# Performance work log

Hardware: AMD Instinct MI355X
Metric: run time of the kernel (lower is better)

The kernel has to match this reference:

```python
import math
import jax
import jax.numpy as jnp
from jax import lax
import numpy as np

D_MODEL = 2048
BATCH = 4
SEQ = 2048
DEPTH = 2

CTX_LEN = 256
GRID_W = 64
EPS = 1e-6
N_BRANCH = 3

POOL_WINDOWS = (2, 4, 8, 16)
POOL_WIDTH = D_MODEL // 2
POOL_GROUP = POOL_WIDTH // len(POOL_WINDOWS)

DIFF_HEADS = 8
DIFF_HEAD_DIM = 64
DIFF_VDIM = 2 * DIFF_HEAD_DIM
DIFF_WIDTH = DIFF_HEADS * DIFF_VDIM
ROPE_THETA = 10000.0
Q_BLOCK = 128

GLA_HEADS = 4
GLA_DV = D_MODEL // 2 // GLA_HEADS
GLA_DK = GLA_DV // 2
GLA_KW = GLA_HEADS * GLA_DK
GLA_VW = GLA_HEADS * GLA_DV
GLA_RANK = 16
GLA_NORMALIZER = 16.0
GLA_CHUNK = 64

IN_SIZES = (POOL_WIDTH, POOL_WIDTH,
            DIFF_WIDTH, DIFF_WIDTH, DIFF_WIDTH, DIFF_WIDTH,
            GLA_KW, GLA_KW, GLA_VW, GLA_VW,
            GLA_RANK, GLA_RANK,
            N_BRANCH * D_MODEL)
D_IN = sum(IN_SIZES)


def split_in(z):
    idx = np.cumsum(IN_SIZES)[:-1].tolist()
    return jnp.split(z, idx, axis=-1)


def rms_norm(x, gain):
    xf = x.astype(jnp.float32)
    y = xf * lax.rsqrt(jnp.mean(xf * xf, axis=-1, keepdims=True) + EPS)
    return (y * gain.astype(jnp.float32)).astype(x.dtype)


def axial_rope(rows, cols):
    n_freq = DIFF_HEAD_DIM // 4
    inv = ROPE_THETA ** (-jnp.arange(n_freq, dtype=jnp.float32) / n_freq)
    ang = jnp.concatenate([rows.astype(jnp.float32)[:, None] * inv,
                           cols.astype(jnp.float32)[:, None] * inv], axis=-1)
    return jnp.cos(ang), jnp.sin(ang)


def apply_rope(t, cos, sin):
    half = DIFF_HEAD_DIM // 2
    tf = t.astype(jnp.float32)
    t1, t2 = tf[..., :half], tf[..., half:]
    cs = cos[None, :, None, None, :]
    sn = sin[None, :, None, None, :]
    return jnp.concatenate([t1 * cs - t2 * sn, t2 * cs + t1 * sn], axis=-1).astype(t.dtype)


def pool_mix(u, w_grp, scale):
    B, L, _ = u.shape
    uf = u.astype(jnp.float32)
    cs = jnp.concatenate([jnp.zeros_like(uf[:, :1]), jnp.cumsum(uf, axis=1)], axis=1)
    t = jnp.arange(L)
    groups = []
    for gi, w in enumerate(POOL_WINDOWS):
        sl = slice(gi * POOL_GROUP, (gi + 1) * POOL_GROUP)
        hi = jnp.clip(t + w // 2, 0, L)
        lo = jnp.clip(t - w // 2, 0, L)
        cnt = (hi - lo).astype(jnp.float32)[None, :, None]
        mean = (cs[:, hi, sl] - cs[:, lo, sl]) / cnt
        groups.append(mean - uf[:, :, sl])
    d = jnp.stack(groups, axis=2)
    y = jnp.einsum('blgc,gcd->blgd', d, w_grp.astype(jnp.float32)).reshape(B, L, POOL_WIDTH)
    return (y * scale.astype(jnp.float32)).astype(u.dtype)


def diff_attend(q, k, v, lam):
    s = jnp.einsum('bqhjd,bkhjd->bhjqk', q, k).astype(jnp.float32) * DIFF_HEAD_DIM ** -0.5
    p = jax.nn.softmax(s, axis=-1)
    a = p[:, :, 0] - lam * p[:, :, 1]
    return jnp.einsum('bhqk,bkhe->bqhe', a.astype(v.dtype), v)


def diff_post(o, subln, lambda_init):
    B, L = o.shape[:2]
    return (rms_norm(o, subln) * (1.0 - lambda_init)).reshape(B, L, DIFF_WIDTH)


def gla_log_decay(lr, w2, b):
    return jax.nn.log_sigmoid((lr @ w2 + b).astype(jnp.float32)) / GLA_NORMALIZER


def gla_chunk_scan(q, k, v, g, s0):
    B, L, H, _ = q.shape
    n = L // GLA_CHUNK
    C = GLA_CHUNK

    def chunks(t):
        return jnp.moveaxis(t.reshape(B, n, C, H, t.shape[-1]), 1, 0)

    lower = jnp.tril(jnp.ones((C, C), dtype=bool))[None, :, :, None, None]

    def step(s, inp):
        qc, kc, vc, gc = inp
        b = jnp.cumsum(gc, axis=1)
        o = jnp.einsum('bthk,bhkv->bthv', qc * jnp.exp(b), s)
        rel = jnp.exp(jnp.where(lower, b[:, :, None] - b[:, None], -jnp.inf))
        att = jnp.einsum('bthk,btshk,bshk->bhts', qc, rel, kc)
        o = o + jnp.einsum('bhts,bshv->bthv', att, vc)
        b_last = b[:, -1]
        s = s * jnp.exp(b_last)[..., None] + jnp.einsum(
            'bshk,bshv->bhkv', kc * jnp.exp(b_last[:, None] - b), vc)
        return s, o

    s, o = lax.scan(step, s0, (chunks(q), chunks(k), chunks(v), chunks(g)))
    return jnp.moveaxis(o, 0, 1).reshape(B, L, H, v.shape[-1]), s


def gla_final_state(k, v, g):
    b = jnp.cumsum(g, axis=1)
    return jnp.einsum('blhk,blhv->bhkv', k * jnp.exp(b[:, -1:] - b), v)


def gla_post(o, gain, gate):
    B, L = o.shape[:2]
    return rms_norm(o, gain).reshape(B, L, GLA_VW).astype(gate.dtype) * jax.nn.silu(gate)


def flip(t):
    return jnp.flip(t, axis=1)


def merge_branches(pool_o, diff_o, gla_o, mg, wbp, wbd, wbg, w_out):
    gp, gd, gg = jnp.split(jax.nn.sigmoid(mg), N_BRANCH, axis=-1)
    y = gp * (pool_o @ wbp) + gd * (diff_o @ wbd) + gg * (gla_o @ wbg)
    return y @ w_out


def hybrid_layer(x, ctx, c, c_ctx, cos, sin, norm_g, w_ada, b_ada, w_in, pool_w, pool_scale,
                 q_norm, k_norm, lam_q1, lam_k1, lam_q2, lam_k2, subln,
                 wgf, bgf, wgb, bgb, gla_norm, wbp, wbd, wbg, w_out,
                 lambda_init, need_ctx_out):
    B, L, _ = x.shape
    Lc = ctx.shape[1]
    shift, scale, gate = jnp.split(jax.nn.silu(c) @ w_ada + b_ada, 3, axis=-1)
    shift_c, scale_c, gate_c = jnp.split(jax.nn.silu(c_ctx) @ w_ada + b_ada, 3, axis=-1)
    h = rms_norm(x, norm_g) * (1.0 + scale[:, None]) + shift[:, None]
    hc = rms_norm(ctx, norm_g) * (1.0 + scale_c) + shift_c
    (pu, pg, dq, dk, dv, dg, gq, gk, gv, gg, glf, glb, mg) = split_in(h @ w_in)
    (pu_c, pg_c, dq_c, dk_c, dv_c, dg_c, gq_c, gk_c, gv_c, gg_c, glf_c, glb_c, mg_c) = split_in(hc @ w_in)

    pool_l = pool_mix(pu, pool_w, pool_scale) * jax.nn.silu(pg)

    def qk_heads(t, gain):
        return rms_norm(t.reshape(t.shape[0], t.shape[1], DIFF_HEADS, 2, DIFF_HEAD_DIM), gain)

    lam = (jnp.exp(jnp.sum(lam_q1.astype(jnp.float32) * lam_k1.astype(jnp.float32)))
           - jnp.exp(jnp.sum(lam_q2.astype(jnp.float32) * lam_k2.astype(jnp.float32)))
           + lambda_init)
    q_l = apply_rope(qk_heads(dq, q_norm), cos, sin)
    k_l = apply_rope(qk_heads(dk, k_norm), cos, sin)
    v_l = dv.reshape(B, L, DIFF_HEADS, DIFF_VDIM)
    k_c = qk_heads(dk_c, k_norm)
    v_c = dv_c.reshape(B, Lc, DIFF_HEADS, DIFF_VDIM)
    k_all = jnp.concatenate([k_c, k_l], axis=1)
    v_all = jnp.concatenate([v_c, v_l], axis=1)
    nb = L // Q_BLOCK
    qb = jnp.swapaxes(q_l.reshape(B, nb, Q_BLOCK, DIFF_HEADS, 2, DIFF_HEAD_DIM), 0, 1)
    o_l = lax.map(lambda qq: diff_attend(qq, k_all, v_all, lam), qb)
    o_l = jnp.swapaxes(o_l, 0, 1).reshape(B, L, DIFF_HEADS, DIFF_VDIM)
    diff_l = diff_post(o_l, subln, lambda_init) * jax.nn.silu(dg)

    def gla_inputs(tq, tk, tv, tlf, tlb):
        n = tq.shape[1]
        q_ = (tq.astype(jnp.float32) * GLA_DK ** -0.5).reshape(B, n, GLA_HEADS, GLA_DK)
        k_ = tk.astype(jnp.float32).reshape(B, n, GLA_HEADS, GLA_DK)
        v_ = tv.astype(jnp.float32).reshape(B, n, GLA_HEADS, GLA_DV)
        gf_ = gla_log_decay(tlf, wgf, bgf).reshape(B, n, GLA_HEADS, GLA_DK)
        gb_ = gla_log_decay(tlb, wgb, bgb).reshape(B, n, GLA_HEADS, GLA_DK)
        return q_, k_, v_, gf_, gb_

    ql, kl, vl, gfl, gbl = gla_inputs(gq, gk, gv, glf, glb)
    qc, kc, vc, gfc, gbc = gla_inputs(gq_c, gk_c, gv_c, glf_c, glb_c)
    s0 = jnp.zeros((B, GLA_HEADS, GLA_DK, GLA_DV), jnp.float32)
    if need_ctx_out:
        oc_f, s_f = gla_chunk_scan(qc, kc, vc, gfc, s0)
        oc_b, s_b = gla_chunk_scan(flip(qc), flip(kc), flip(vc), flip(gbc), s0)
        gla_c = gla_post(oc_f + flip(oc_b), gla_norm, gg_c)
    else:
        s_f = gla_final_state(kc, vc, gfc)
        s_b = gla_final_state(flip(kc), flip(vc), flip(gbc))
    ol_f, _ = gla_chunk_scan(ql, kl, vl, gfl, s_f)
    ol_b, _ = gla_chunk_scan(flip(ql), flip(kl), flip(vl), flip(gbl), s_b)
    gla_l = gla_post(ol_f + flip(ol_b), gla_norm, gg)

    x_new = x + gate[:, None] * merge_branches(pool_l, diff_l, gla_l, mg, wbp, wbd, wbg, w_out)
    if need_ctx_out:
        pool_c = pool_mix(pu_c, pool_w, pool_scale) * jax.nn.silu(pg_c)
        q_c = qk_heads(dq_c, q_norm)
        o_c = diff_attend(q_c, k_c, v_c, lam)
        diff_c = diff_post(o_c, subln, lambda_init) * jax.nn.silu(dg_c)
        ctx_new = ctx + gate_c * merge_branches(pool_c, diff_c, gla_c, mg_c, wbp, wbd, wbg, w_out)
    else:
        ctx_new = ctx
    return x_new, ctx_new


def setup_inputs(seed: int = 0) -> dict:
    key = jax.random.key(seed)
    ks = jax.random.split(key, 32)
    D = D_MODEL
    NL = DEPTH

    def nrm(k, shape, s):
        return jax.random.normal(k, shape, jnp.float32) * s

    return {
        "x": nrm(ks[0], (BATCH, SEQ, D), 1.0),
        "c": nrm(ks[1], (BATCH, D), 1.0),
        "ctx": nrm(ks[2], (BATCH, CTX_LEN, D), 1.0),
        "c_ctx": nrm(ks[3], (D,), 1.0),
        "norm_g": 1.0 + nrm(ks[4], (NL, D), 0.02),
        "w_ada": nrm(ks[5], (NL, D, 3 * D), 0.5 * D ** -0.5),
        "b_ada": nrm(ks[6], (NL, 3 * D), 0.01),
        "w_in": nrm(ks[7], (NL, D, D_IN), D ** -0.5),
        "pool_w": nrm(ks[8], (NL, len(POOL_WINDOWS), POOL_GROUP, POOL_GROUP), POOL_GROUP ** -0.5),
        "pool_scale": 1.0 + nrm(ks[9], (NL, POOL_WIDTH), 0.02),
        "diff_q_norm": 1.0 + nrm(ks[10], (NL, DIFF_HEAD_DIM), 0.02),
        "diff_k_norm": 1.0 + nrm(ks[11], (NL, DIFF_HEAD_DIM), 0.02),
        "diff_lam_q1": nrm(ks[12], (NL, DIFF_HEAD_DIM), 0.1),
        "diff_lam_k1": nrm(ks[13], (NL, DIFF_HEAD_DIM), 0.1),
        "diff_lam_q2": nrm(ks[14], (NL, DIFF_HEAD_DIM), 0.1),
        "diff_lam_k2": nrm(ks[15], (NL, DIFF_HEAD_DIM), 0.1),
        "diff_subln": 1.0 + nrm(ks[16], (NL, DIFF_VDIM), 0.02),
        "gla_w_gate_f": nrm(ks[17], (NL, GLA_RANK, GLA_KW), GLA_RANK ** -0.5),
        "gla_b_gate_f": nrm(ks[18], (NL, GLA_KW), 0.01),
        "gla_w_gate_b": nrm(ks[19], (NL, GLA_RANK, GLA_KW), GLA_RANK ** -0.5),
        "gla_b_gate_b": nrm(ks[20], (NL, GLA_KW), 0.01),
        "gla_norm": 1.0 + nrm(ks[21], (NL, GLA_DV), 0.02),
        "w_branch_pool": nrm(ks[22], (NL, POOL_WIDTH, D), POOL_WIDTH ** -0.5),
        "w_branch_diff": nrm(ks[23], (NL, DIFF_WIDTH, D), DIFF_WIDTH ** -0.5),
        "w_branch_gla": nrm(ks[24], (NL, GLA_VW, D), GLA_VW ** -0.5),
        "w_out": nrm(ks[25], (NL, D, D), D ** -0.5),
    }


def reference(x, c, ctx, c_ctx, norm_g, w_ada, b_ada, w_in, pool_w, pool_scale,
              diff_q_norm, diff_k_norm, diff_lam_q1, diff_lam_k1, diff_lam_q2, diff_lam_k2,
              diff_subln, gla_w_gate_f, gla_b_gate_f, gla_w_gate_b, gla_b_gate_b, gla_norm,
              w_branch_pool, w_branch_diff, w_branch_gla, w_out):
    L = x.shape[1]
# ... rest of the reference not shown
```

## Files before the change

kernel.hip:

```cpp
#include <hip/hip_runtime.h>
#include <hip/hip_cooperative_groups.h>
#include <cstdio>
#include <cstdint>
namespace cg = cooperative_groups;

#ifndef MK_N_LAUNCHES
#define MK_N_LAUNCHES 1
#endif

#define LAS __attribute__((address_space(3)))
typedef unsigned short bf16_t;
typedef short bf16x8 __attribute__((ext_vector_type(8)));
typedef float f32x4 __attribute__((ext_vector_type(4)));
typedef float f32x16 __attribute__((ext_vector_type(16)));
typedef unsigned u32x4 __attribute__((ext_vector_type(4)));
typedef unsigned u32x2 __attribute__((ext_vector_type(2)));

constexpr int DM = 2048, NB = 4, SEQ = 2048, LC = 256, ML = NB * SEQ, MC = NB * LC, MT = ML + MC;
constexpr int DIN = 15392, NZ = 15616;
constexpr int ZC_PU = 0, ZC_PG = 1024, ZC_DQ = 2048, ZC_DK = 3072, ZC_DV = 4096, ZC_DG = 5120, ZC_GQ = 6144, ZC_GK = 6656, ZC_GV = 7168, ZC_GG = 8192, ZC_LR = 9216, ZC_MG = 9472;
constexpr int LK = LC + SEQ;
constexpr float EPS = 1e-6f, LOG2E = 1.4426950408889634f;
constexpr int NPH = 15;

// ... 283 lines not shown
                    else { u32x4 w; w.x = cvt_pk_bf16(r0[0], r0[1]); w.y = cvt_pk_bf16(r0[2], r0[3]); w.z = cvt_pk_bf16(r1[0], r1[1]); w.w = cvt_pk_bf16(r1[2], r1[3]);
                        *(u32x4*)(y + (size_t)row * DM + col) = w; }
                    __builtin_amdgcn_sched_barrier(0);
                }
    }
};
struct EpiMerge3 {
    static constexpr bool PERM = true, AFTER_DRAIN = false;
    bf16_t* y; const bf16_t* zg;
    __device__ __forceinline__ void operator()(f32x4 (&acc)[2][2][4][2], const Unit& u, int wr, int wc, int fr, int fq) const {
        const int row0 = u.pm * BM + wr * 64 + fr, col0 = u.pn * BM + wc * 32 + 8 * fq;
#pragma unroll
        for (int ai = 0; ai < 2; ++ai)
#pragma unroll
            for (int m = 0; m < 4; ++m)
#pragma unroll
                for (int bj = 0; bj < 2; ++bj) {
                    const int row = row0 + ai * HALF + m * 16, col = col0 + bj * HALF;
                    const bf16_t* zp = zg + (size_t)row * NZ + col + u.seg * 2048;
                    float ga[8]; unpack8(*(const u32x4*)zp, ga);
                    if (u.seg < 2) {
                        float gb[8]; unpack8(*(const u32x4*)(zp + 2048), gb);
#pragma unroll
                        for (int e = 0; e < 8; ++e) { const float ea = __expf(-fminf(fmaxf(ga[e], -30.f), 30.f)), eb = __expf(-fminf(fmaxf(gb[e], -30.f), 30.f));
                            const float ratio = (1.f + eb) / (1.f + ea); acc[ai][bj][m][e >> 2][e & 3] *= ratio; }
                    } else {
                        float r[8];
#pragma unroll
                        for (int e = 0; e < 8; ++e) r[e] = acc[ai][bj][m][e >> 2][e & 3] / (1.f + __expf(-fminf(fmaxf(ga[e], -30.f), 30.f)));
                        u32x4 w; w.x = cvt_pk_bf16(r[0], r[1]); w.y = cvt_pk_bf16(r[2], r[3]); w.z = cvt_pk_bf16(r[4], r[5]); w.w = cvt_pk_bf16(r[6], r[7]);
                        *(u32x4*)(y + (size_t)row * DM + col) = w;
                    }
                    __builtin_amdgcn_sched_barrier(0);
                }
    }
};
struct EpiOut {
    static constexpr bool PERM = true, AFTER_DRAIN = false;
    const float* xlat; const float* xctx; float* xnew; const float* mod;
    __device__ __forceinline__ void operator()(const f32x4 (&acc)[2][2][4][2], const Unit& u, int wr, int wc, int fr, int fq) const {
        const int row0 = u.pm * BM + wr * 64 + fr, col0 = u.pn * BM + wc * 32 + 8 * fq;
        const int tile_row = u.pm * BM; const int mr = tile_row < ML ? tile_row / SEQ : 4;
        const float* xo = tile_row < ML ? xlat : (xctx - (size_t)ML * DM);
        const float* gm = mod + mr * 6144 + 4096;
#pragma unroll
        for (int ai = 0; ai < 2; ++ai)
#pragma unroll
            for (int m = 0; m < 4; ++m)
#pragma unroll
                for (int bj = 0; bj < 2; ++bj) {
                    const int row = row0 + ai * HALF + m * 16, col = col0 + bj * HALF;
                    const f32x4 g0 = *(const f32x4*)(gm + col), g1 = *(const f32x4*)(gm + col + 4);
                    const float* xp = xo + (size_t)row * DM + col;
                    const f32x4 r0 = *(const f32x4*)xp + g0 * acc[ai][bj][m][0], r1 = *(const f32x4*)(xp + 4) + g1 * acc[ai][bj][m][1];
                    float* op = xnew + (size_t)row * DM + col;
                    *(f32x4*)op = r0; *(f32x4*)(op + 4) = r1;
                    __builtin_amdgcn_sched_barrier(0);
                }
    }
};
}

struct Args { const float* in[26]; float* out; unsigned char* ws; int ph_lo, ph_hi; };
enum { I_X = 0, I_C, I_CTX, I_CCTX, I_NORMG, I_WADA, I_BADA, I_WIN, I_POOLW, I_POOLS, I_QNORM, I_KNORM, I_LQ1, I_LK1, I_LQ2, I_LK2, I_SUBLN, I_WGF, I_BGF, I_WGB, I_BGB, I_GLAN, I_WBP, I_WBD, I_WBG, I_WOUT };

__device__ __forceinline__ const float* inp(int i) { const float* const volatile __attribute__((address_space(4)))* kp = (const float* const volatile __attribute__((address_space(4)))*)__builtin_amdgcn_kernarg_segment_ptr(); const GAS float* q = (const GAS float*)kp[i]; asm volatile("" : "+s"(q)); return (const float*)q; }
__device__ __forceinline__ float* arg_out() { float* const volatile __attribute__((address_space(4)))* kp = (float* const volatile __attribute__((address_space(4)))*)__builtin_amdgcn_kernarg_segment_ptr(); GAS float* q = (GAS float*)kp[26]; asm volatile("" : "+s"(q)); return (float*)q; }
__device__ __forceinline__ void transpose_item(const float* W, int K, int N, bf16_t* WT, int row_off, LAS float* scr, int kb, int nb, int lane) {
    const int k0 = 64 * kb, n0 = 32 * nb;
    float tv[32];
#pragma unroll
    for (int i = 0; i < 32; ++i) { const int kk = 2 * i + (lane >> 5); tv[i] = __builtin_nontemporal_load(W + (size_t)(k0 + kk) * N + n0 + (lane & 31)); }
#pragma unroll
    for (int i = 0; i < 32; ++i) { const int kk = 2 * i + (lane >> 5); scr[kk * 33 + (lane & 31)] = tv[i]; }
    asm volatile("s_waitcnt lgkmcnt(0)" ::: "memory");
    const int c = lane & 7;
#pragma unroll
    for (int j = 0; j < 4; ++j) { const int n = (lane >> 3) + 8 * j; const LAS float* s = scr + (8 * c) * 33 + n;
        u32x4 o; o.x = cvt_pk_bf16(s[0 * 33], s[1 * 33]); o.y = cvt_pk_bf16(s[2 * 33], s[3 * 33]); o.z = cvt_pk_bf16(s[4 * 33], s[5 * 33]); o.w = cvt_pk_bf16(s[6 * 33], s[7 * 33]);
        *(u32x4*)(WT + (size_t)(row_off + n0 + n) * K + k0 + 8 * c) = o; }
    asm volatile("s_waitcnt lgkmcnt(0)" ::: "memory");
}

__device__ __forceinline__ void phase_p0(const Args& a, LAS unsigned char* lds) {
    const int tid = opaque_tid(), lane = tid & 63, wave = __builtin_amdgcn_readfirstlane(tid >> 6), G = opaque_s(gridDim.x);
    unsigned char* ws = opaque_ptr(a.ws);
    {
        LAS float* sc = (LAS float*)(lds + 69632);
        LAS float* part = (LAS float*)(lds + 69632 + 40960);
        if (BID < 192) {
            for (int i = tid; i < 5 * 2048; i += 512) { const int r = i >> 11, k = i & 2047; const float v = r < 4 ? inp(I_C)[r * 2048 + k] : inp(I_CCTX)[k]; sc[i] = silu_f(v); }
            __syncthreads();
        }
        for (int it = BID; it < 192; it += G) {
            const int l = it / 96, cgp = it % 96, col = cgp * 64 + lane;
            const float* W = inp(I_WADA) + (size_t)l * 2048 * 6144 + col;
            float acc[5] = {0.f, 0.f, 0.f, 0.f, 0.f};
#pragma unroll 32
            for (int kk = 0; kk < 256; ++kk) { const int k = wave * 256 + kk; const float wv = __builtin_nontemporal_load(W + (size_t)k * 6144);
#pragma unroll
                for (int r = 0; r < 5; ++r) acc[r] += sc[r * 2048 + k] * wv; }
#pragma unroll
            for (int r = 0; r < 5; ++r) part[(wave * 5 + r) * 64 + lane] = acc[r];
            __syncthreads();
            if (tid < 320) { const int r = tid >> 6, ln = tid & 63; float s = inp(I_BADA)[l * 6144 + cgp * 64 + ln];
#pragma unroll
                for (int w = 0; w < 8; ++w) s += part[(w * 5 + r) * 64 + ln];
                ((float*)(ws + OFF_MOD))[(l * 5 + r) * 6144 + cgp * 64 + ln] = s; }
            __syncthreads();
        }
    }
    if (BID == G - 1 && wave == 0) {
        for (int l = 0; l < 2; ++l) {
            const float s1 = wave_sum(inp(I_LQ1)[l * 64 + lane] * inp(I_LK1)[l * 64 + lane]);
            const float s2 = wave_sum(inp(I_LQ2)[l * 64 + lane] * inp(I_LK2)[l * 64 + lane]);
            const float mq = wave_max(fabsf(inp(I_QNORM)[l * 64 + lane])), mk = wave_max(fabsf(inp(I_KNORM)[l * 64 + lane]));
            const float lam_init = 0.8f - 0.6f * expf(-0.3f * (float)l);
            if (lane == 0) { float* sp = (float*)(ws + OFF_SCAL) + l * 4; sp[0] = expf(s1) - expf(s2) + lam_init; sp[1] = 8.f * LOG2E * mq * mk; sp[2] = lam_init; sp[3] = 0.f; }
        }
    }
    {
        const int nper = 224 * 2048 * 2 / 16;
        for (int i = BID * 512 + tid; i < 2 * nper; i += G * 512) { const int l = i / nper, j = i % nper;
            *(u32x4*)(ws + OFF_WIN + (size_t)l * SZ_WIN + (size_t)9248 * DM * 2 + (size_t)j * 16) = (u32x4){0u, 0u, 0u, 0u}; }
    }
    {
        LAS float* scr = (LAS float*)(lds + wave * 8704);
        const int gw = BID * 8 + wave, NGW = G * 8;
        constexpr int I_IN = 32 * 481, I_B = 16 * 64, I_O = 32 * 64, I_P = 4 * 32, PER_L = I_IN + 3 * I_B + I_O + I_P;
        for (int it = gw; it < 2 * PER_L; it += NGW) {
            const int l = it / PER_L; int r = it % PER_L;
            if (r < I_IN) { const int kb = r / 481, nb = r % 481;
                transpose_item(inp(I_WIN) + (size_t)l * DM * DIN, DM, DIN, (bf16_t*)(ws + OFF_WIN + (size_t)l * SZ_WIN), nb >= 289 ? 224 : 0, scr, kb, nb, lane); continue; }
            r -= I_IN;
            if (r < 3 * I_B) { const int br = r / I_B, rr = r % I_B; const float* W = (br == 0 ? inp(I_WBP) : br == 1 ? inp(I_WBD) : inp(I_WBG)) + (size_t)l * 1024 * DM;
                transpose_item(W, 1024, DM, (bf16_t*)(ws + OFF_WB + (size_t)l * SZ_WB + (size_t)br * DM * 1024 * 2), 0, scr, rr / 64, rr % 64, lane); continue; }
            r -= 3 * I_B;
            if (r < I_O) { transpose_item(inp(I_WOUT) + (size_t)l * DM * DM, DM, DM, (bf16_t*)(ws + OFF_WOUT + (size_t)l * SZ_WOUT), 0, scr, r / 64, r % 64, lane); continue; }
            r -= I_O;
            { const int g = r / 32, rr = r % 32;
              transpose_item(inp(I_POOLW) + (size_t)(l * 4 + g) * 65536, 256, 256, (bf16_t*)(ws + OFF_POOLT + (size_t)l * SZ_POOLT + (size_t)g * 65536 * 2), 0, scr, rr / 8, rr % 8, lane); }
        }
    }
}

__device__ __forceinline__ void phase_norm(const Args& a, int l) {
    const int tid = opaque_tid(), lane = tid & 63, wave = tid >> 6, G = opaque_s(gridDim.x);
    const int gw = BID * 8 + wave, NGW = G * 8;
    const float* mod = (const float*)(opaque_ptr(a.ws) + OFF_MOD) + (size_t)l * 5 * 6144;
    const float* x1 = (const float*)(opaque_ptr(a.ws) + OFF_X1);
    bf16_t* h = (bf16_t*)(opaque_ptr(a.ws) + OFF_H);
    const float* ng = inp(I_NORMG) + l * DM;
    for (int row = gw; row < MT; row += NGW) {
        const float* src = (l == 0) ? (row < ML ? inp(I_X) + (size_t)row * DM : inp(I_CTX) + (size_t)(row - ML) * DM) : x1 + (size_t)row * DM;
        const int mr = row < ML ? row / SEQ : 4;
        const float* md = mod + mr * 6144;
        f32x4 v[8]; float ss = 0.f;
#pragma unroll
        for (int j = 0; j < 8; ++j) { v[j] = *(const f32x4*)(src + 4 * lane + 256 * j); ss += (v[j][0] * v[j][0] + v[j][1] * v[j][1]) + (v[j][2] * v[j][2] + v[j][3] * v[j][3]); }
        ss = wave_sum(ss);
        const float rstd = rsqrtf(ss * (1.f / DM) + EPS);
#pragma unroll
        for (int j = 0; j < 8; ++j) { const int idx = 4 * lane + 256 * j;
            const f32x4 gg = *(const f32x4*)(ng + idx), sc = *(const f32x4*)(md + 2048 + idx), sh = *(const f32x4*)(md + idx);
            f32x4 o;
#pragma unroll
            for (int e = 0; e < 4; ++e) o[e] = v[j][e] * rstd * gg[e] * (1.f + sc[e]) + sh[e];
            u32x2 w; w.x = cvt_pk_bf16(o[0], o[1]); w.y = cvt_pk_bf16(o[2], o[3]);
            *(u32x2*)(h + (size_t)row * DM + idx) = w; }
    }
}

__device__ __forceinline__ int vt_pos(int key) { const int k = key & 15; return (key & ~15) | (((k >> 2) & 1) << 3) | (k & 3) | (((k >> 3) & 1) << 2); }

__device__ __forceinline__ void phase_prep(const Args& a, int l, LAS unsigned char* lds) {
    const int tid = opaque_tid(), lane = tid & 63, wave = tid >> 6, G = opaque_s(gridDim.x);
    unsigned char* ws = opaque_ptr(a.ws);
    const bf16_t* z = (const bf16_t*)(ws + OFF_Z);
    const bool need_ctx = (l == 0);
    for (int it = BID; it < 1440; it += G) {
        if (it < 576) {
            const int c = it >> 2, cgp = it & 3, rb = 64 * c;
            LAS float* lrs = (LAS float*)lds;
            LAS float* segs = (LAS float*)(lds + 8192);
            for (int i = tid; i < 64 * 32; i += 512) { const int r = i >> 5, cc = i & 31; lrs[i] = bf2f(z[(size_t)(rb + r) * NZ + ZC_LR + cc]); }
            __syncthreads();
            const int seg = tid >> 6, cp = tid & 63, ch = cgp * 128 + 2 * cp;
            typedef float f32x2v __attribute__((ext_vector_type(2)));
            const float* wgf = inp(I_WGF) + (size_t)l * 16 * 512 + ch; const float* wgb = inp(I_WGB) + (size_t)l * 16 * 512 + ch;
            f32x2v wf[16], wb[16];
#pragma unroll
            for (int r = 0; r < 16; ++r) { wf[r] = *(const f32x2v*)(wgf + r * 512); wb[r] = *(const f32x2v*)(wgb + r * 512); }
            const f32x2v bfv = *(const f32x2v*)(inp(I_BGF) + l * 512 + ch), bbv = *(const f32x2v*)(inp(I_BGB) + l * 512 + ch);
            f32x2v gf[8], gb[8]; f32x2v sf = {0.f, 0.f}, sb = {0.f, 0.f};
#pragma unroll
            for (int i = 0; i < 8; ++i) { const int t = seg * 8 + i; f32x2v af = bfv, ab = bbv;
#pragma unroll
                for (int r4 = 0; r4 < 4; ++r4) { const f32x4 lf = *(const LAS f32x4*)(lrs + t * 32 + 4 * r4), lb = *(const LAS f32x4*)(lrs + t * 32 + 16 + 4 * r4);
#pragma unroll
                    for (int e = 0; e < 4; ++e) { af += lf[e] * wf[4 * r4 + e]; ab += lb[e] * wb[4 * r4 + e]; } }
                gf[i].x = logsig_f(af.x) * (1.f / 16.f); gf[i].y = logsig_f(af.y) * (1.f / 16.f);
                gb[i].x = logsig_f(ab.x) * (1.f / 16.f); gb[i].y = logsig_f(ab.y) * (1.f / 16.f); sf += gf[i]; sb += gb[i]; }
            *(LAS f32x2v*)(segs + seg * 128 + 2 * cp) = sf; *(LAS f32x2v*)(segs + 1024 + seg * 128 + 2 * cp) = sb;
            __syncthreads();
            f32x2v pf = {0.f, 0.f}, pb = {0.f, 0.f}, totf = {0.f, 0.f}, totb = {0.f, 0.f};
#pragma unroll
            for (int s2 = 0; s2 < 8; ++s2) { const f32x2v vf = *(const LAS f32x2v*)(segs + s2 * 128 + 2 * cp), vb = *(const LAS f32x2v*)(segs + 1024 + s2 * 128 + 2 * cp);
                totf += vf; totb += vb; if (s2 < seg) { pf += vf; pb += vb; } }
            unsigned* gq0 = (unsigned*)(ws + OFF_GQ), *gq1 = (unsigned*)(ws + OFF_GQ + SZ_G);
            unsigned* gk0 = (unsigned*)(ws + OFF_GK), *gk1 = (unsigned*)(ws + OFF_GK + SZ_G);
            bf16_t* gh0 = (bf16_t*)(ws + OFF_GH), *gh1 = (bf16_t*)(ws + OFF_GH + SZ_G);
            f32x2v h0[8], h1[8];
#pragma unroll
            for (int i = 0; i < 8; ++i) { const int t = seg * 8 + i;
                pf += gf[i]; const f32x2v bs = totb - pb; pb += gb[i];
                const size_t row = rb + t;
                const unsigned qw = *(const unsigned*)(z + row * NZ + ZC_GQ + ch), kw = *(const unsigned*)(z + row * NZ + ZC_GK + ch);
                const float q0 = bflo(qw) * 0.08838834764831845f, q1 = bfhi(qw) * 0.08838834764831845f, k0 = bflo(kw), k1 = bfhi(kw);
                const size_t o = (row * 512 + ch) >> 1;
                gq0[o] = cvt_pk_bf16(q0 * __expf(pf.x), q1 * __expf(pf.y)); gk0[o] = cvt_pk_bf16(k0 * __expf(-pf.x), k1 * __expf(-pf.y));
                gq1[o] = cvt_pk_bf16(q0 * __expf(bs.x), q1 * __expf(bs.y)); gk1[o] = cvt_pk_bf16(k0 * __expf(-bs.x), k1 * __expf(-bs.y));
                h0[i].x = k0 * __expf(totf.x - pf.x); h0[i].y = k1 * __expf(totf.y - pf.y);
                h1[i].x = k0 * __expf(totb.x - bs.x); h1[i].y = k1 * __expf(totb.y - bs.y); }
            {
#pragma unroll
                for (int cc = 0; cc < 2; ++cc) { u32x4 w0, w1;
                    w0.x = cvt_pk_bf16(h0[0][cc], h0[1][cc]); w0.y = cvt_pk_bf16(h0[2][cc], h0[3][cc]); w0.z = cvt_pk_bf16(h0[4][cc], h0[5][cc]); w0.w = cvt_pk_bf16(h0[6][cc], h0[7][cc]);
                    w1.x = cvt_pk_bf16(h1[0][cc], h1[1][cc]); w1.y = cvt_pk_bf16(h1[2][cc], h1[3][cc]); w1.z = cvt_pk_bf16(h1[4][cc], h1[5][cc]); w1.w = cvt_pk_bf16(h1[6][cc], h1[7][cc]);
                    const size_t oh = ((size_t)c * 512 + ch + cc) * 64 + seg * 8;
                    *(u32x4*)(gh0 + oh) = w0; *(u32x4*)(gh1 + oh) = w1; } }
            if (seg == 0) { float* dec = (float*)(ws + OFF_DEC);
                *(f32x2v*)(dec + (size_t)c * 512 + ch) = (f32x2v){__expf(totf.x), __expf(totf.y)}; *(f32x2v*)(dec + (size_t)(144 + c) * 512 + ch) = (f32x2v){__expf(totb.x), __expf(totb.y)}; }
            __syncthreads();
        } else if (it < 864) {
            const int rb = 32 * (it - 576); if (!need_ctx && rb >= ML) continue;
            const int seq0 = rb < ML ? (rb / SEQ) * SEQ : ML + ((rb - ML) / LC) * LC; const int L = rb < ML ? SEQ : LC;
            bf16_t* dp = (bf16_t*)(ws + OFF_DPOOL); bf16_t* pgt = (bf16_t*)(ws + OFF_PGATE);
            const int ch8 = 8 * (tid & 127), tg = tid >> 7, hw = 1 << (ch8 >> 8);
            const int tl0 = rb - seq0 + 8 * tg;
            float psc[8];
#pragma unroll
            for (int e = 0; e < 8; ++e) psc[e] = inp(I_POOLS)[l * 1024 + ch8 + e];
            const bf16_t* zc = z + (size_t)seq0 * NZ + ZC_PU + ch8;
            float sm[8] = {0.f, 0.f, 0.f, 0.f, 0.f, 0.f, 0.f, 0.f};
            { const int lo = max(tl0 - hw, 0), hi = min(tl0 + hw, L);
              for (int p = lo; p < hi; ++p) { float u[8]; unpack8(*(const u32x4*)(zc + (size_t)p * NZ), u);
#pragma unroll
                  for (int e = 0; e < 8; ++e) sm[e] += u[e]; } }
#pragma unroll
            for (int t = 0; t < 8; ++t) { const int tl = tl0 + t; const int lo = max(tl - hw, 0), hi = min(tl + hw, L);
                const float rc = 1.f / (float)(hi - lo);
                float cur[8], pgv[8], ua[8], ur[8];
                unpack8(*(const u32x4*)(zc + (size_t)tl * NZ), cur); unpack8(*(const u32x4*)(zc + (size_t)tl * NZ + (ZC_PG - ZC_PU)), pgv);
                unpack8(*(const u32x4*)(zc + (size_t)min(tl + hw, L - 1) * NZ), ua); unpack8(*(const u32x4*)(zc + (size_t)max(tl - hw, 0) * NZ), ur);
                const float ma = (tl + hw < L) ? 1.f : 0.f, mr = (tl - hw >= 0) ? 1.f : 0.f;
                u32x4 wd, wg;
                wd.x = cvt_pk_bf16(sm[0] * rc - cur[0], sm[1] * rc - cur[1]); wd.y = cvt_pk_bf16(sm[2] * rc - cur[2], sm[3] * rc - cur[3]);
                wd.z = cvt_pk_bf16(sm[4] * rc - cur[4], sm[5] * rc - cur[5]); wd.w = cvt_pk_bf16(sm[6] * rc - cur[6], sm[7] * rc - cur[7]);
                wg.x = cvt_pk_bf16(psc[0] * silu_f(pgv[0]), psc[1] * silu_f(pgv[1])); wg.y = cvt_pk_bf16(psc[2] * silu_f(pgv[2]), psc[3] * silu_f(pgv[3]));
                wg.z = cvt_pk_bf16(psc[4] * silu_f(pgv[4]), psc[5] * silu_f(pgv[5])); wg.w = cvt_pk_bf16(psc[6] * silu_f(pgv[6]), psc[7] * silu_f(pgv[7]));
                const size_t o = (size_t)(seq0 + tl) * 1024 + ch8;
                *(u32x4*)(dp + o) = wd; *(u32x4*)(pgt + o) = wg;
#pragma unroll
                for (int e = 0; e < 8; ++e) sm[e] += ma * ua[e] - mr * ur[e]; }
        } else {
            const int vi = it - 864, isg = vi >= 288, vj = isg ? vi - 288 : vi, c = vj >> 1, hv = vj & 1, rb = 64 * c;
            int b, key0; if (rb < ML) { b = rb >> 11; key0 = LC + (rb & 2047); } else { b = (rb - ML) >> 8; key0 = (rb - ML) & 255; }
            bf16_t* vT = (bf16_t*)(ws + OFF_VT); bf16_t* gvT = (bf16_t*)(ws + OFF_GVT);
#pragma unroll
            for (int i = 0; i < 8; ++i) { const int idx = tid + 512 * i, key = idx & 63, c8 = (idx >> 6) * 8;
                const u32x4 w = *(const u32x4*)(z + (size_t)(rb + key) * NZ + (isg ? ZC_GV : ZC_DV) + hv * 512 + c8);
                const unsigned ww[4] = {w.x, w.y, w.z, w.w}; const int pos = isg ? key : vt_pos(key);
#pragma unroll
                for (int e = 0; e < 8; ++e) *(LAS bf16_t*)(lds + (c8 + e) * 144 + pos * 2) = (bf16_t)((e & 1) ? (ww[e >> 1] >> 16) : (ww[e >> 1] & 0xffffu)); }
            __syncthreads();
#pragma unroll
            for (int i = 0; i < 8; ++i) { const int idx = tid + 512 * i, col = idx >> 3, k8 = idx & 7, colg = hv * 512 + col, h = colg >> 7, v = colg & 127;
                bf16_t* dst = isg ? gvT + ((size_t)c * 1024 + colg) * 64 + k8 * 8 : vT + ((size_t)(b * 8 + h) * 128 + v) * LK + key0 + k8 * 8;
                *(u32x4*)dst = *(const LAS u32x4*)(lds + col * 144 + k8 * 16); }
            __syncthreads();
        }
    }
    {
        const int gw = BID * 8 + wave, NGW = G * 8;
        bf16_t* qn = (bf16_t*)(ws + OFF_QN); bf16_t* qnc = (bf16_t*)(ws + OFF_QNC); bf16_t* kn = (bf16_t*)(ws + OFF_KN);
        for (int it = gw; it < MT * 2; it += NGW) {
            const int row = it >> 1, which = it & 1;
            const bool isctx = row >= ML; int b, t; if (!isctx) { b = row >> 11; t = row & 2047; } else { b = (row - ML) >> 8; t = (row - ML) & 255; }
            const bf16_t* zr = z + (size_t)row * NZ;
            {
                if (which == 0 && isctx && !need_ctx) continue;
                float x[16]; const bf16_t* src = zr + (which == 0 ? ZC_DQ : ZC_DK) + 16 * lane;
                unpack8(*(const u32x4*)src, x); unpack8(*(const u32x4*)(src + 8), x + 8);
                float ss = 0.f;
#pragma unroll
                for (int e = 0; e < 16; ++e) ss += x[e] * x[e];
                ss += __shfl_xor(ss, 1); ss += __shfl_xor(ss, 2);
                const float rstd = rsqrtf(ss * (1.f / 64.f) + EPS);
                const int m = lane & 3, sh = lane >> 2, h = sh >> 1, j = sh & 1;
                const float* gain = (which == 0 ? inp(I_QNORM) : inp(I_KNORM)) + l * 64 + 16 * m;
                float y[16];
#pragma unroll
                for (int e = 0; e < 16; ++e) y[e] = x[e] * rstd * gain[e];
                if (!isctx) {
                    const float posf = (float)((m & 1) ? (t & 63) : (t >> 6));
#pragma unroll
                    for (int e = 0; e < 16; ++e) { const float yp = __shfl_xor(y[e], 2);
                        const float ang = posf * exp2f(-(float)e * 0.8304820237218405f);
                        const float cs = __cosf(ang), sn = __sinf(ang);
                        y[e] = (m < 2) ? (y[e] * cs - yp * sn) : (y[e] * cs + yp * sn); }
                }
                bf16_t* dst;
                if (which == 0) {
#pragma unroll
                    for (int e = 0; e < 16; ++e) y[e] *= 0.125f * LOG2E;
                    dst = isctx ? qnc + (((size_t)(b * 8 + h) * 2 + j) * LC + t) * 64 + 16 * m : qn + (((size_t)(b * 8 + h) * 2 + j) * SEQ + t) * 64 + 16 * m;
                } else dst = kn + (((size_t)(b * 8 + h) * 2 + j) * LK + (isctx ? t : LC + t)) * 64 + 16 * m;
                u32x4 w0, w1;
                w0.x = cvt_pk_bf16(y[0], y[1]); w0.y = cvt_pk_bf16(y[2], y[3]); w0.z = cvt_pk_bf16(y[4], y[5]); w0.w = cvt_pk_bf16(y[6], y[7]);
                w1.x = cvt_pk_bf16(y[8], y[9]); w1.y = cvt_pk_bf16(y[10], y[11]); w1.z = cvt_pk_bf16(y[12], y[13]); w1.w = cvt_pk_bf16(y[14], y[15]);
                *(u32x4*)dst = w0; *(u32x4*)(dst + 8) = w1;
            }
        }
    }
}

constexpr int GL_Q = 0, GL_K = 17408, GL_KH = 34816, GL_VT = 53248, GL_ATT = 57856, GL_ST = 67072;
__device__ __forceinline__ void gla_unit(const Args& a, int l, LAS unsigned char* lds, int item) {
    const int tid = opaque_tid(), lane = tid & 63, w = __builtin_amdgcn_readfirstlane(tid >> 6);
    const int vs = item & 7, dir = (item >> 3) & 1, h = (item >> 4) & 3, b = item >> 6;
    const bool need_ctx = (l == 0);
    unsigned char* ws = opaque_ptr(a.ws);
    const bf16_t* z = (const bf16_t*)(ws + OFF_Z);
    const bf16_t* gq = (const bf16_t*)(ws + OFF_GQ + dir * SZ_G) + h * 128;
    const bf16_t* gk = (const bf16_t*)(ws + OFF_GK + dir * SZ_G) + h * 128;
    const bf16_t* gh = (const bf16_t*)(ws + OFF_GH + dir * SZ_G) + (size_t)h * 128 * 64;
    const float* dec = (const float*)(ws + OFF_DEC) + (size_t)dir * 144 * 512 + h * 128;
    bf16_t* od = (bf16_t*)(ws + OFF_OF + (size_t)dir * MT * 1024 * 2) + h * 256 + vs * 32;
    const bf16_t* gvt = (const bf16_t*)(ws + OFF_GVT) + (size_t)(h * 256 + vs * 32) * 64;
    const int fr = lane & 15, fq = lane >> 4;
    f32x4 sacc[2] = {(f32x4){0.f, 0.f, 0.f, 0.f}, (f32x4){0.f, 0.f, 0.f, 0.f}};
    for (int i = tid; i < 32 * 136 / 2; i += 512) ((LAS unsigned*)(lds + GL_ST))[i] = 0u;
    u32x4 rq[2], rk[2], rh[2], rv; float rdec;
    auto rowbase = [&](int s) -> int { if (s < 4) { const int ci = dir == 0 ? s : 3 - s; return ML + b * LC + 64 * ci; } const int ci = dir == 0 ? s - 4 : 35 - s; return b * SEQ + 64 * ci; };
#define GLA_LOAD(s) do { const int _rb = rowbase(s); _Pragma("unroll") for (int _i = 0; _i < 2; ++_i) { const int _idx = tid + 512 * _i, _r = _idx >> 4, _c = (_idx & 15) * 8; const size_t _o = (size_t)(_rb + _r) * 512 + _c; \
        rq[_i] = *(const u32x4*)(gq + _o); rk[_i] = *(const u32x4*)(gk + _o); rh[_i] = *(const u32x4*)(gh + ((size_t)(_rb >> 6) * 512 + (_idx >> 3)) * 64 + (_idx & 7) * 8); } \
        if (tid < 256) rv = *(const u32x4*)(gvt + ((size_t)(_rb >> 6) * 1024 + (tid >> 3)) * 64 + (tid & 7) * 8); \
// ... 228 lines not shown
}

#define XB_TMO      128
#define XB_XCNT(j)  (256  + 64 * (j))
#define XB_XSUB(j)  (1280 + 64 * (j))
#define XB_XGEN(j)  (2304 + 64 * (j))
#define XB_TOP      3328
#define XB_TOPGEN   3392
#define XCD_BAR_WORDS 3456
#define XB_SPIN_CAP (1u << 18)

__device__ __forceinline__ unsigned xb_ld(unsigned* p)              { return __hip_atomic_load(p, __ATOMIC_RELAXED, __HIP_MEMORY_SCOPE_AGENT); }
__device__ __forceinline__ unsigned xb_add(unsigned* p, unsigned v) { return __hip_atomic_fetch_add(p, v, __ATOMIC_RELAXED, __HIP_MEMORY_SCOPE_AGENT); }
__device__ __forceinline__ unsigned xb_xcc_id() { return (unsigned)__builtin_amdgcn_s_getreg((3 << 11) | 20) & 0xFu; }
#define XB_SPIN(cond, bar) do { unsigned _sp = 0; while (cond) { __builtin_amdgcn_s_sleep(1); \
    if ((++_sp & 255u) == 0u) { if (xb_ld(&(bar)[XB_TMO])) break; if (_sp > XB_SPIN_CAP) { atomicAdd(&(bar)[XB_TMO], 1u); break; } } } } while (0)

struct XcdBarrier {
    unsigned* bar; unsigned x;
    volatile LAS unsigned* st;
};

__device__ __forceinline__ XcdBarrier xcd_barrier_post(unsigned* bar, volatile LAS unsigned* st) {
    XcdBarrier b; b.bar = bar; b.x = xb_xcc_id(); b.st = st;
    if (threadIdx.x == 0) (void)xb_add(&bar[XB_XCNT(b.x)], 1u);
    return b;
}
__device__ __forceinline__ void xcd_barrier_complete(unsigned* bar, unsigned x, unsigned& nloc, unsigned& nx) {
    const unsigned G = gridDim.x * gridDim.y * gridDim.z;
    unsigned sum, cnt, mine, sp = 0u;
    for (;;) {
        sum = 0u; cnt = 0u; mine = 0u;
#pragma unroll
        for (unsigned j = 0; j < 16; ++j) { const unsigned c = xb_ld(&bar[XB_XCNT(j)]); sum += c; cnt += (c > 0u) ? 1u : 0u; mine = (j == x) ? c : mine; }
        if (sum == G) break;
        __builtin_amdgcn_s_sleep(1);
        if ((++sp & 255u) == 0u) { if (xb_ld(&bar[XB_TMO])) break; if (sp > XB_SPIN_CAP) { atomicAdd(&bar[XB_TMO], 1u); break; } }
    }
    nloc = mine > 0u ? mine : 1u; nx = cnt > 0u ? cnt : 1u;
}

__device__ __forceinline__ void xcd_barrier(const XcdBarrier& b) {
    asm volatile("s_waitcnt vmcnt(0)" ::: "memory");
    __syncthreads();
    if (threadIdx.x == 0) {
        unsigned* bar = b.bar;
        __builtin_amdgcn_s_waitcnt(0);
        unsigned nloc = b.st[0], nx = b.st[1];
        if (nloc == 0u) { xcd_barrier_complete(bar, b.x, nloc, nx); b.st[0] = nloc; b.st[1] = nx; }
        const unsigned old = xb_add(&bar[XB_XSUB(b.x)], 1u);
        const unsigned gen = old / nloc;
        if (old + 1u == (gen + 1u) * nloc) {
            __builtin_amdgcn_fence(__ATOMIC_RELEASE, "agent");
            asm volatile("s_waitcnt vmcnt(0)" ::: "memory");
            const unsigned og = xb_add(&bar[XB_TOP], 1u);
            const unsigned tg = og / nx;
            if (og + 1u == (tg + 1u) * nx) xb_add(&bar[XB_TOPGEN], 1u);
            else XB_SPIN(xb_ld(&bar[XB_TOPGEN]) == tg, bar);
            __builtin_amdgcn_fence(__ATOMIC_ACQUIRE, "agent");
            xb_add(&bar[XB_XGEN(b.x)], 1u);
            asm volatile("s_waitcnt vmcnt(0)" ::: "memory");
        } else {
            XB_SPIN(xb_ld(&bar[XB_XGEN(b.x)]) == gen, bar);
            __builtin_amdgcn_fence(__ATOMIC_ACQUIRE, "agent");
            asm volatile("s_waitcnt vmcnt(0)" ::: "memory");
        }
    }
    __syncthreads();
}

#ifndef REPEAT_K
#define REPEAT_K -1
#endif
#define SEAM() do { XcdBarrier xb; xb.bar = (unsigned*)(opaque_ptr(a.ws) + OFF_BAR); xb.x = xb_xcc_id(); xb.st = (volatile LAS unsigned*)(lds + 131072 + 512); xcd_barrier(xb); } while (0)
#define REP(k) for (int rep_ = 0; rep_ < (REPEAT_K == (k) ? 2 : 1); ++rep_)
template <int l> __device__ __forceinline__ void run_layer(const Args& a, LAS unsigned char* lds) {
    constexpr int Mout = (l == 0) ? MT : ML;
    REP(0) phase_norm(a, l);
    SEAM();
    REP(1) {
        unsigned char* ws = opaque_ptr(a.ws); const int G = opaque_s(gridDim.x);
        pg8::Gemm g{(const bf16_t*)(ws + OFF_H), (const bf16_t*)(ws + OFF_WIN + (size_t)l * SZ_WIN), MT, NZ, DM, DM, DM, 0};
        pg8::EpiBf16 E{(bf16_t*)(ws + OFF_Z), NZ};
        if (l == 0) { pg8::StaticOrder S; S.init(MT, NZ, G, BID); pg8::gemm_phase<pg8::EpiBf16, pg8::StaticOrder, true, true>(lds, g, S, E); }
        else { pg8::CtxSkipOrder S; S.init(G, BID); pg8::gemm_phase<pg8::EpiBf16, pg8::CtxSkipOrder, true, true>(lds, g, S, E); }
    }
    SEAM();
    REP(2) phase_prep(a, l, lds);
    SEAM();
    REP(3) phase_mix(a, l, lds);
    SEAM();
    REP(4) phase_post(a, l);
    SEAM();
    REP(5) {
        unsigned char* ws = opaque_ptr(a.ws); const int G = opaque_s(gridDim.x);
        pg8::SegOrder3 S; S.base.init(Mout, DM, G, BID);
        const bf16_t* wb = (const bf16_t*)(ws + OFF_WB + (size_t)l * SZ_WB);
        pg8::Gemm g{(const bf16_t*)(ws + OFF_POOLO), wb, Mout, DM, 1024, 1024, 1024, 0,
                    (const bf16_t*)(ws + OFF_DIFFO), (const bf16_t*)(ws + OFF_GLAO), wb + (size_t)DM * 1024, wb + (size_t)2 * DM * 1024};
        pg8::EpiMerge3 E{(bf16_t*)(ws + OFF_H), (const bf16_t*)(ws + OFF_Z) + ZC_MG};
        pg8::gemm_phase<pg8::EpiMerge3, pg8::SegOrder3, true, true, 3>(lds, g, S, E);
    }
    SEAM();
    REP(6) {
        unsigned char* ws = opaque_ptr(a.ws); const int G = opaque_s(gridDim.x);
        pg8::Gemm g{(const bf16_t*)(ws + OFF_H), (const bf16_t*)(ws + OFF_WOUT + (size_t)l * SZ_WOUT), Mout, DM, DM, DM, DM, 0};
        pg8::StaticOrder S; S.init(Mout, DM, G, BID);
        pg8::EpiOut E{l == 0 ? inp(I_X) : (const float*)(ws + OFF_X1), l == 0 ? inp(I_CTX) : (const float*)(ws + OFF_X1) + (size_t)ML * DM,
                      l == 0 ? (float*)(ws + OFF_X1) : arg_out(), (const float*)(ws + OFF_MOD) + (size_t)l * 5 * 6144};
        pg8::gemm_phase<pg8::EpiOut, pg8::StaticOrder, true, true>(lds, g, S, E);
    }
}

__global__ void __launch_bounds__(512, 2) hybrid_fwd(Args a) {
    extern __shared__ __attribute__((aligned(16))) unsigned char smem[];
    LAS unsigned char* lds = (LAS unsigned char*)smem;
    cg::grid_group grid = cg::this_grid();
    volatile LAS unsigned* bst = (volatile LAS unsigned*)(lds + 131072 + 512);
    if (threadIdx.x < 2) bst[threadIdx.x] = 0u;
    __syncthreads();
    (void)xcd_barrier_post((unsigned*)(a.ws + OFF_BAR), bst);
    REP(7) phase_p0(a, lds);
    grid.sync();
    run_layer<0>(a, lds);
    SEAM();
    run_layer<1>(a, lds);
}

extern "C" void kernel_launch(void* const* d_in, const int* in_sizes, int n_in, void* d_out, int out_size, void* d_ws, size_t ws_size, hipStream_t stream) {
    static int grid = 0;
    if (grid == 0) {
        if (n_in != 26 || out_size != ML * DM || ws_size < WS_END) { fprintf(stderr, "kernel_launch: expected 26 inputs, out %d, ws >= %zu; got n_in %d out %d ws %zu\n", ML * DM, (size_t)WS_END, n_in, out_size, ws_size); grid = -1; return; }
        int dev = 0, cus = 0, per_cu = 0;
        if (hipGetDevice(&dev) != hipSuccess || hipDeviceGetAttribute(&cus, hipDeviceAttributeMultiprocessorCount, dev) != hipSuccess) { grid = -1; return; }
        if (hipFuncSetAttribute((const void*)hybrid_fwd, hipFuncAttributeMaxDynamicSharedMemorySize, LDS_BYTES) != hipSuccess) { fprintf(stderr, "kernel_launch: hipFuncSetAttribute failed\n"); grid = -1; return; }
        if (hipOccupancyMaxActiveBlocksPerMultiprocessor(&per_cu, (const void*)hybrid_fwd, 512, LDS_BYTES) != hipSuccess || per_cu < 1) { fprintf(stderr, "kernel_launch: occupancy query says %d blocks per CU\n", per_cu); (void)hipGetLastError(); grid = -1; return; }
        grid = cus;
    }
    if (grid < 0) return;
    if (hipMemsetAsync((char*)d_ws + OFF_BAR, 0, BAR_BYTES, stream) != hipSuccess) { fprintf(stderr, "kernel_launch: memset of the barrier words failed\n"); return; }
    Args a{};
    for (int i = 0; i < 26; ++i) a.in[i] = (const float*)d_in[i];
    a.out = (float*)d_out; a.ws = (unsigned char*)d_ws;
    a.ph_lo = 0; a.ph_hi = NPH;
    void* args[] = {&a};
    const hipError_t e = hipLaunchCooperativeKernel((const void*)hybrid_fwd, dim3(grid), dim3(512), args, LDS_BYTES, stream);
    if (e != hipSuccess) fprintf(stderr, "kernel_launch: cooperative launch failed: %s (grid %d)\n", hipGetErrorString(e), grid);
}
```

Baseline: 2.438 ms.

## Defer layer-1 weight conversion into idle blocks after merge GEMM; stage pool rows in LDS

The layer-1 adaLN projection and bf16 weight transposes move out of the initial prologue. They now run inside layer 0 after the branch-merge GEMM, on blocks that have no tile in that GEMM's last wave, so the work fills what would otherwise be idle time before the barrier. The pooling mixer also stages a window of pool-input rows in LDS instead of re-reading them from global memory per tap, and loads gate values and scales with vector loads. The cost is extra LDS traffic and two block barriers per pooling item, and possible imbalance if the leftover-tile blocks take longer than the gap.

```diff
diff --git a/kernel.hip b/kernel.hip
--- a/kernel.hip
+++ b/kernel.hip
@@ -389,34 +389,58 @@
     asm volatile("s_waitcnt lgkmcnt(0)" ::: "memory");
 }
 
+__device__ __forceinline__ void ada_items(const Args& a, LAS unsigned char* lds, int l, int bidx, int nb) {
+    const int tid = opaque_tid(), lane = tid & 63, wave = __builtin_amdgcn_readfirstlane(tid >> 6);
+    unsigned char* ws = opaque_ptr(a.ws);
+    LAS float* sc = (LAS float*)(lds + 69632);
+    LAS float* part = (LAS float*)(lds + 69632 + 40960);
+    if (bidx < 96) {
+        for (int i = tid; i < 5 * 2048; i += 512) { const int r = i >> 11, k = i & 2047; const float v = r < 4 ? inp(I_C)[r * 2048 + k] : inp(I_CCTX)[k]; sc[i] = silu_f(v); }
+        __syncthreads();
+    }
+    for (int it = bidx; it < 96; it += nb) {
+        const int cgp = it, col = cgp * 64 + lane;
+        const float* W = inp(I_WADA) + (size_t)l * 2048 * 6144 + col;
+        float acc[5] = {0.f, 0.f, 0.f, 0.f, 0.f};
+#pragma unroll 32
+        for (int kk = 0; kk < 256; ++kk) { const int k = wave * 256 + kk; const float wv = __builtin_nontemporal_load(W + (size_t)k * 6144);
+#pragma unroll
+            for (int r = 0; r < 5; ++r) acc[r] += sc[r * 2048 + k] * wv; }
+#pragma unroll
+        for (int r = 0; r < 5; ++r) part[(wave * 5 + r) * 64 + lane] = acc[r];
+        __syncthreads();
+        if (tid < 320) { const int r = tid >> 6, ln = tid & 63; float s2 = inp(I_BADA)[l * 6144 + cgp * 64 + ln];
+#pragma unroll
+            for (int w = 0; w < 8; ++w) s2 += part[(w * 5 + r) * 64 + ln];
+            ((float*)(ws + OFF_MOD))[(l * 5 + r) * 6144 + cgp * 64 + ln] = s2; }
+        __syncthreads();
+    }
+}
+
+__device__ __forceinline__ void convert_layer_weights(const Args& a, LAS unsigned char* lds, int l, int widx, int nw) {
+    const int lane = opaque_tid() & 63, wave = __builtin_amdgcn_readfirstlane((int)threadIdx.x >> 6);
+    unsigned char* ws = opaque_ptr(a.ws);
+    LAS float* scr = (LAS float*)(lds + wave * 8704);
+    constexpr int I_IN = 32 * 481, I_B = 16 * 64, I_O = 32 * 64, I_P = 4 * 32, PER_L = I_IN + 3 * I_B + I_O + I_P;
+    for (int it = widx; it < PER_L; it += nw) {
+        int r = it;
+        if (r < I_IN) { const int kb = r / 481, nb = r % 481;
+            transpose_item(inp(I_WIN) + (size_t)l * DM * DIN, DM, DIN, (bf16_t*)(ws + OFF_WIN + (size_t)l * SZ_WIN), nb >= 289 ? 224 : 0, scr, kb, nb, lane); continue; }
+        r -= I_IN;
+        if (r < 3 * I_B) { const int br = r / I_B, rr = r % I_B; const float* W = (br == 0 ? inp(I_WBP) : br == 1 ? inp(I_WBD) : inp(I_WBG)) + (size_t)l * 1024 * DM;
+            transpose_item(W, 1024, DM, (bf16_t*)(ws + OFF_WB + (size_t)l * SZ_WB + (size_t)br * DM * 1024 * 2), 0, scr, rr / 64, rr % 64, lane); continue; }
+        r -= 3 * I_B;
+        if (r < I_O) { transpose_item(inp(I_WOUT) + (size_t)l * DM * DM, DM, DM, (bf16_t*)(ws + OFF_WOUT + (size_t)l * SZ_WOUT), 0, scr, r / 64, r % 64, lane); continue; }
+        r -= I_O;
+        { const int g = r / 32, rr = r % 32;
+          transpose_item(inp(I_POOLW) + (size_t)(l * 4 + g) * 65536, 256, 256, (bf16_t*)(ws + OFF_POOLT + (size_t)l * SZ_POOLT + (size_t)g * 65536 * 2), 0, scr, rr / 8, rr % 8, lane); }
+    }
+}
+
 __device__ __forceinline__ void phase_p0(const Args& a, LAS unsigned char* lds) {
     const int tid = opaque_tid(), lane = tid & 63, wave = __builtin_amdgcn_readfirstlane(tid >> 6), G = opaque_s(gridDim.x);
     unsigned char* ws = opaque_ptr(a.ws);
-    {
-        LAS float* sc = (LAS float*)(lds + 69632);
-        LAS float* part = (LAS float*)(lds + 69632 + 40960);
-        if (BID < 192) {
-            for (int i = tid; i < 5 * 2048; i += 512) { const int r = i >> 11, k = i & 2047; const float v = r < 4 ? inp(I_C)[r * 2048 + k] : inp(I_CCTX)[k]; sc[i] = silu_f(v); }
-            __syncthreads();
-        }
-        for (int it = BID; it < 192; it += G) {
-            const int l = it / 96, cgp = it % 96, col = cgp * 64 + lane;
-            const float* W = inp(I_WADA) + (size_t)l * 2048 * 6144 + col;
-            float acc[5] = {0.f, 0.f, 0.f, 0.f, 0.f};
-#pragma unroll 32
-            for (int kk = 0; kk < 256; ++kk) { const int k = wave * 256 + kk; const float wv = __builtin_nontemporal_load(W + (size_t)k * 6144);
-#pragma unroll
-                for (int r = 0; r < 5; ++r) acc[r] += sc[r * 2048 + k] * wv; }
-#pragma unroll
-            for (int r = 0; r < 5; ++r) part[(wave * 5 + r) * 64 + lane] = acc[r];
-            __syncthreads();
-            if (tid < 320) { const int r = tid >> 6, ln = tid & 63; float s = inp(I_BADA)[l * 6144 + cgp * 64 + ln];
-#pragma unroll
-                for (int w = 0; w < 8; ++w) s += part[(w * 5 + r) * 64 + ln];
-                ((float*)(ws + OFF_MOD))[(l * 5 + r) * 6144 + cgp * 64 + ln] = s; }
-            __syncthreads();
-        }
-    }
+    ada_items(a, lds, 0, BID, G);
     if (BID == G - 1 && wave == 0) {
         for (int l = 0; l < 2; ++l) {
             const float s1 = wave_sum(inp(I_LQ1)[l * 64 + lane] * inp(I_LK1)[l * 64 + lane]);
@@ -431,24 +455,7 @@
         for (int i = BID * 512 + tid; i < 2 * nper; i += G * 512) { const int l = i / nper, j = i % nper;
             *(u32x4*)(ws + OFF_WIN + (size_t)l * SZ_WIN + (size_t)9248 * DM * 2 + (size_t)j * 16) = (u32x4){0u, 0u, 0u, 0u}; }
     }
-    {
-        LAS float* scr = (LAS float*)(lds + wave * 8704);
-        const int gw = BID * 8 + wave, NGW = G * 8;
-        constexpr int I_IN = 32 * 481, I_B = 16 * 64, I_O = 32 * 64, I_P = 4 * 32, PER_L = I_IN + 3 * I_B + I_O + I_P;
-        for (int it = gw; it < 2 * PER_L; it += NGW) {
-            const int l = it / PER_L; int r = it % PER_L;
-            if (r < I_IN) { const int kb = r / 481, nb = r % 481;
-                transpose_item(inp(I_WIN) + (size_t)l * DM * DIN, DM, DIN, (bf16_t*)(ws + OFF_WIN + (size_t)l * SZ_WIN), nb >= 289 ? 224 : 0, scr, kb, nb, lane); continue; }
-            r -= I_IN;
-            if (r < 3 * I_B) { const int br = r / I_B, rr = r % I_B; const float* W = (br == 0 ? inp(I_WBP) : br == 1 ? inp(I_WBD) : inp(I_WBG)) + (size_t)l * 1024 * DM;
-                transpose_item(W, 1024, DM, (bf16_t*)(ws + OFF_WB + (size_t)l * SZ_WB + (size_t)br * DM * 1024 * 2), 0, scr, rr / 64, rr % 64, lane); continue; }
-            r -= 3 * I_B;
-            if (r < I_O) { transpose_item(inp(I_WOUT) + (size_t)l * DM * DM, DM, DM, (bf16_t*)(ws + OFF_WOUT + (size_t)l * SZ_WOUT), 0, scr, r / 64, r % 64, lane); continue; }
-            r -= I_O;
-            { const int g = r / 32, rr = r % 32;
-              transpose_item(inp(I_POOLW) + (size_t)(l * 4 + g) * 65536, 256, 256, (bf16_t*)(ws + OFF_POOLT + (size_t)l * SZ_POOLT + (size_t)g * 65536 * 2), 0, scr, rr / 8, rr % 8, lane); }
-        }
-    }
+    convert_layer_weights(a, lds, 0, BID * 8 + wave, G * 8);
 }
 
 __device__ __forceinline__ void phase_norm(const Args& a, int l) {
@@ -542,24 +549,33 @@
         } else if (it < 864) {
             const int rb = 32 * (it - 576); if (!need_ctx && rb >= ML) continue;
             const int seq0 = rb < ML ? (rb / SEQ) * SEQ : ML + ((rb - ML) / LC) * LC; const int L = rb < ML ? SEQ : LC;
+            const int ts = rb - seq0;
             bf16_t* dp = (bf16_t*)(ws + OFF_DPOOL); bf16_t* pgt = (bf16_t*)(ws + OFF_PGATE);
+#pragma unroll
+            for (int i = 0; i < 12; ++i) { const int idx = tid + 512 * i, rr = idx >> 7, c8 = (idx & 127) * 8, p = ts - 8 + rr;
+                if (p >= 0 && p < L) *(LAS u32x4*)(lds + rr * 2048 + c8 * 2) = *(const u32x4*)(z + (size_t)(seq0 + p) * NZ + ZC_PU + c8); }
+            __syncthreads();
             const int ch8 = 8 * (tid & 127), tg = tid >> 7, hw = 1 << (ch8 >> 8);
-            const int tl0 = rb - seq0 + 8 * tg;
+            const int tl0 = ts + 8 * tg;
             float psc[8];
-#pragma unroll
-            for (int e = 0; e < 8; ++e) psc[e] = inp(I_POOLS)[l * 1024 + ch8 + e];
-            const bf16_t* zc = z + (size_t)seq0 * NZ + ZC_PU + ch8;
+            { const float* pp = inp(I_POOLS) + l * 1024 + ch8; const f32x4 p0 = *(const f32x4*)pp, p1 = *(const f32x4*)(pp + 4);
+#pragma unroll
+              for (int e = 0; e < 4; ++e) { psc[e] = p0[e]; psc[4 + e] = p1[e]; } }
+            u32x4 pgw[8];
+#pragma unroll
+            for (int t = 0; t < 8; ++t) pgw[t] = *(const u32x4*)(z + (size_t)(seq0 + tl0 + t) * NZ + ZC_PG + ch8);
+            const LAS unsigned char* lc = lds + ch8 * 2 - (ts - 8) * 2048;
             float sm[8] = {0.f, 0.f, 0.f, 0.f, 0.f, 0.f, 0.f, 0.f};
             { const int lo = max(tl0 - hw, 0), hi = min(tl0 + hw, L);
-              for (int p = lo; p < hi; ++p) { float u[8]; unpack8(*(const u32x4*)(zc + (size_t)p * NZ), u);
+              for (int p = lo; p < hi; ++p) { float u[8]; unpack8(*(const LAS u32x4*)(lc + p * 2048), u);
 #pragma unroll
                   for (int e = 0; e < 8; ++e) sm[e] += u[e]; } }
 #pragma unroll
             for (int t = 0; t < 8; ++t) { const int tl = tl0 + t; const int lo = max(tl - hw, 0), hi = min(tl + hw, L);
-                const float rc = 1.f / (float)(hi - lo);
+                const float rc = __builtin_amdgcn_rcpf((float)(hi - lo));
                 float cur[8], pgv[8], ua[8], ur[8];
-                unpack8(*(const u32x4*)(zc + (size_t)tl * NZ), cur); unpack8(*(const u32x4*)(zc + (size_t)tl * NZ + (ZC_PG - ZC_PU)), pgv);
-                unpack8(*(const u32x4*)(zc + (size_t)min(tl + hw, L - 1) * NZ), ua); unpack8(*(const u32x4*)(zc + (size_t)max(tl - hw, 0) * NZ), ur);
+                unpack8(*(const LAS u32x4*)(lc + tl * 2048), cur); unpack8(pgw[t], pgv);
+                unpack8(*(const LAS u32x4*)(lc + min(tl + hw, L - 1) * 2048), ua); unpack8(*(const LAS u32x4*)(lc + max(tl - hw, 0) * 2048), ur);
                 const float ma = (tl + hw < L) ? 1.f : 0.f, mr = (tl - hw >= 0) ? 1.f : 0.f;
                 u32x4 wd, wg;
                 wd.x = cvt_pk_bf16(sm[0] * rc - cur[0], sm[1] * rc - cur[1]); wd.y = cvt_pk_bf16(sm[2] * rc - cur[2], sm[3] * rc - cur[3]);
@@ -570,6 +586,7 @@
                 *(u32x4*)(dp + o) = wd; *(u32x4*)(pgt + o) = wg;
 #pragma unroll
                 for (int e = 0; e < 8; ++e) sm[e] += ma * ua[e] - mr * ur[e]; }
+            __syncthreads();
         } else {
             const int vi = it - 864, isg = vi >= 288, vj = isg ? vi - 288 : vi, c = vj >> 1, hv = vj & 1, rb = 64 * c;
             int b, key0; if (rb < ML) { b = rb >> 11; key0 = LC + (rb & 2047); } else { b = (rb - ML) >> 8; key0 = (rb - ML) & 255; }
@@ -964,7 +981,8 @@
         unsigned char* ws = opaque_ptr(a.ws); const int G = opaque_s(gridDim.x);
         pg8::Gemm g{(const bf16_t*)(ws + OFF_H), (const bf16_t*)(ws + OFF_WIN + (size_t)l * SZ_WIN), MT, NZ, DM, DM, DM, 0};
         pg8::EpiBf16 E{(bf16_t*)(ws + OFF_Z), NZ};
-        if (l == 0) { pg8::StaticOrder S; S.init(MT, NZ, G, BID); pg8::gemm_phase<pg8::EpiBf16, pg8::StaticOrder, true, true>(lds, g, S, E); }
+        if (l == 0) { pg8::StaticOrder S; S.init(MT, NZ, G, BID); pg8::gemm_phase<pg8::EpiBf16, pg8::StaticOrder, true, true>(lds, g, S, E);
+ }
         else { pg8::CtxSkipOrder S; S.init(G, BID); pg8::gemm_phase<pg8::EpiBf16, pg8::CtxSkipOrder, true, true>(lds, g, S, E); }
     }
     SEAM();
@@ -982,6 +1000,11 @@
                     (const bf16_t*)(ws + OFF_DIFFO), (const bf16_t*)(ws + OFF_GLAO), wb + (size_t)DM * 1024, wb + (size_t)2 * DM * 1024};
         pg8::EpiMerge3 E{(bf16_t*)(ws + OFF_H), (const bf16_t*)(ws + OFF_Z) + ZC_MG};
         pg8::gemm_phase<pg8::EpiMerge3, pg8::SegOrder3, true, true, 3>(lds, g, S, E);
+        if (l == 0 && rep_ == 0) {
+            const int rem = ((Mout / 256) * (DM / 256)) % G, bid = BID;
+            if (rem == 0) { ada_items(a, lds, 1, bid, G); convert_layer_weights(a, lds, 1, bid * 8 + (int)(threadIdx.x >> 6), G * 8); }
+            else if (bid >= rem) { ada_items(a, lds, 1, G - 1 - bid, G - rem); convert_layer_weights(a, lds, 1, (bid - rem) * 8 + (int)(threadIdx.x >> 6), (G - rem) * 8); }
+        }
     }
     SEAM();
     REP(6) {
```

New measurement: 2.401 ms. About the same (-1.5%).
